# Performance work log

Measured on AMD Instinct MI355X. Metric: run time of the kernel, lower is better.

Reference implementation:

```python
"""One inference step of a hybrid decoder trunk (DEPTH layers, parallel head groups, Hymba-style).

Each layer:
  h = RMSNorm(x); proj = h @ w_in, whose columns are split between two head groups:
    (A) multi-scale causal pooling mixer: 4 channel groups with trailing windows 2/4/8/16
        (cumulative-sum form, mean over available positions minus the token itself),
        then a per-group linear map and a learned per-channel scale;
    (B) RWKV-7 time mixer: 16 heads of 64, token shift, data-dependent decay,
        generalised delta-rule matrix state S <- S diag(w) + (S a) b^T + v k^T, y = S r,
        per-head GroupNorm, r*k bonus term, output gate.
  x = x + concat(A, B) @ w_out
  x = x + SwiGLU(RMSNorm(x))
Final RMSNorm.

Inputs:
  x_prompt    (BATCH, SEQ, D_MODEL)          new sequences at positions 0..SEQ-1
  x_sample    (DEC_BATCH, DEC_SEQ, D_MODEL)  new tokens at positions PAST_LEN..PAST_LEN+DEC_SEQ-1
  state_pool  (DEPTH, DEC_BATCH, POOL_HIST, POOL_WIDTH)             last 15 pooling-mixer input rows
  state_shift (DEPTH, DEC_BATCH, SHIFT_WIDTH)                       last projected RWKV row (token shift)
  state_wkv   (DEPTH, DEC_BATCH, N_HEADS, HEAD_DIM, HEAD_DIM)       RWKV-7 matrix state [value, key]
  followed by the layer weights.
Outputs (tuple):
  y_prompt          (BATCH, SEQ, D_MODEL)
  y_sample          (DEC_BATCH, DEC_SEQ, D_MODEL)
  new_pool_prompt   (DEPTH, BATCH, POOL_HIST, POOL_WIDTH)
  new_shift_prompt  (DEPTH, BATCH, SHIFT_WIDTH)
  new_wkv_prompt    (DEPTH, BATCH, N_HEADS, HEAD_DIM, HEAD_DIM)
  new_pool_sample   (DEPTH, DEC_BATCH, POOL_HIST, POOL_WIDTH)
  new_shift_sample  (DEPTH, DEC_BATCH, SHIFT_WIDTH)
  new_wkv_sample    (DEPTH, DEC_BATCH, N_HEADS, HEAD_DIM, HEAD_DIM)
"""
import jax
import jax.numpy as jnp
from jax import lax

D_MODEL = 2048
BATCH = 4
SEQ = 2048
DEPTH = 1
DEC_BATCH = 128
DEC_SEQ = 1
PAST_LEN = 16384

MIX_WIDTH = D_MODEL
POOL_WIDTH = MIX_WIDTH // 2
RWKV_WIDTH = MIX_WIDTH - POOL_WIDTH
POOL_WINDOWS = (2, 4, 8, 16)
N_POOL_GROUPS = len(POOL_WINDOWS)
POOL_GROUP = POOL_WIDTH // N_POOL_GROUPS
POOL_HIST = max(POOL_WINDOWS) - 1
HEAD_DIM = 64
N_HEADS = RWKV_WIDTH // HEAD_DIM
DECAY_RANK = 64
AAA_RANK = 64
GATE_RANK = 160
SHIFT_WIDTH = 3 * RWKV_WIDTH + DECAY_RANK + AAA_RANK + GATE_RANK
PROJ_WIDTH = POOL_WIDTH + SHIFT_WIDTH
D_FF = ((8 * D_MODEL + 3 * 256 - 1) // (3 * 256)) * 256
RMS_EPS = 1e-6
GN_EPS = 64e-5
NORM_EPS_SQ = 1e-24


def rmsnorm(x, g):
    x32 = x.astype(jnp.float32)
    y = x32 * lax.rsqrt(jnp.mean(x32 * x32, axis=-1, keepdims=True) + RMS_EPS)
    return (y * g.astype(jnp.float32)).astype(x.dtype)


def pool_mixer(u, prev, start, w_pool, pool_scale):
    B, T, _ = u.shape
    full = jnp.concatenate([prev.astype(u.dtype), u], axis=1)
    cs = jnp.pad(jnp.cumsum(full.astype(jnp.float32), axis=1), ((0, 0), (1, 0), (0, 0)))
    pos = (start + jnp.arange(T)).astype(jnp.float32)
    end = POOL_HIST + 1
    means = []
    for g, w in enumerate(POOL_WINDOWS):
        c = slice(g * POOL_GROUP, (g + 1) * POOL_GROUP)
        s = cs[:, end:end + T, c] - cs[:, end - w:end - w + T, c]
        cnt = jnp.minimum(pos + 1.0, float(w))
        means.append(s / cnt[None, :, None])
    pooled = jnp.concatenate(means, axis=-1) - u.astype(jnp.float32)
    pooled = pooled.reshape(B, T, N_POOL_GROUPS, POOL_GROUP)
    out = jnp.einsum('btgc,gcd->btgd', pooled, w_pool.astype(jnp.float32))
    out = out.reshape(B, T, POOL_WIDTH) * pool_scale.astype(jnp.float32)
    return out, full[:, -POOL_HIST:]


def wkv_scan(state0, r, decay, k, v, aa, bb):
    def step(S, inp):
        r_t, w_t, k_t, v_t, a_t, b_t = inp
        Sa = jnp.einsum('bhvk,bhk->bhv', S, a_t)
        S = S * w_t[:, :, None, :] + Sa[..., None] * b_t[:, :, None, :] + v_t[..., None] * k_t[:, :, None, :]
        y = jnp.einsum('bhvk,bhk->bhv', S, r_t)
        return S, y
    xs = (jnp.moveaxis(r, 1, 0), jnp.moveaxis(decay, 1, 0), jnp.moveaxis(k, 1, 0),
          jnp.moveaxis(v, 1, 0), jnp.moveaxis(aa, 1, 0), jnp.moveaxis(bb, 1, 0))
    S, ys = lax.scan(step, state0, xs)
    return jnp.moveaxis(ys, 0, 1), S


def rwkv7_mixer(p, shift_prev, wkv_prev, mu_shift, w0, w2, a0, a2, g2, k_k, k_a, r_k, gn_w, gn_b):
    B, T, _ = p.shape
    C = RWKV_WIDTH
    f32 = jnp.float32
    p32 = p.astype(f32)
    p_prev = jnp.concatenate([shift_prev.astype(f32)[:, None, :], p32[:, :-1]], axis=1)
    pm = p32 + (p_prev - p32) * mu_shift.astype(f32)
    r = pm[..., :C]
    k = pm[..., C:2 * C]
    v = pm[..., 2 * C:3 * C]
    o = 3 * C
    wd = pm[..., o:o + DECAY_RANK]
    o = o + DECAY_RANK
    ad = pm[..., o:o + AAA_RANK]
    o = o + AAA_RANK
    gd = pm[..., o:o + GATE_RANK]
    w = -jax.nn.softplus(-(w0.astype(f32) + jnp.tanh(wd) @ w2.astype(f32))) - 0.5
    decay = jnp.exp(-jnp.exp(w))
    a = jax.nn.sigmoid(a0.astype(f32) + ad @ a2.astype(f32))
    gate = jax.nn.sigmoid(gd) @ g2.astype(f32)
    kk = (k * k_k.astype(f32)).reshape(B, T, N_HEADS, HEAD_DIM)
    kk = kk * lax.rsqrt(jnp.maximum(jnp.sum(kk * kk, axis=-1, keepdims=True), NORM_EPS_SQ))
    k = k * (1.0 + (a - 1.0) * k_a.astype(f32))
    rh = r.reshape(B, T, N_HEADS, HEAD_DIM)
    kh = k.reshape(B, T, N_HEADS, HEAD_DIM)
    vh = v.reshape(B, T, N_HEADS, HEAD_DIM)
    ah = a.reshape(B, T, N_HEADS, HEAD_DIM)
    dh = decay.reshape(B, T, N_HEADS, HEAD_DIM)
    y, wkv_new = wkv_scan(wkv_prev.astype(f32), rh, dh, kh, vh, -kk, kk * ah)
    mu = jnp.mean(y, axis=-1, keepdims=True)
    var = jnp.mean(jnp.square(y - mu), axis=-1, keepdims=True)
    yn = ((y - mu) * lax.rsqrt(var + GN_EPS)).reshape(B, T, C) * gn_w.astype(f32) + gn_b.astype(f32)
    bonus = jnp.sum(rh * kh * r_k.astype(f32), axis=-1, keepdims=True) * vh
    out = (yn + bonus.reshape(B, T, C)) * gate
    return out, p[:, -1], wkv_new


def mixer_block(x, pool_prev, shift_prev, wkv_prev, start, norm_mix, w_in, w_pool, pool_scale,
                mu_shift, w0, w2, a0, a2, g2, k_k, k_a, r_k, gn_w, gn_b, w_out):
    h = rmsnorm(x, norm_mix)
    proj = jnp.einsum('btd,de->bte', h, w_in)
    pool_out, pool_new = pool_mixer(proj[..., :POOL_WIDTH], pool_prev, start, w_pool, pool_scale)
    rwkv_out, shift_new, wkv_new = rwkv7_mixer(proj[..., POOL_WIDTH:], shift_prev, wkv_prev, mu_shift,
                                               w0, w2, a0, a2, g2, k_k, k_a, r_k, gn_w, gn_b)
    mix = jnp.concatenate([pool_out, rwkv_out], axis=-1).astype(x.dtype)
    x = x + jnp.einsum('btc,cd->btd', mix, w_out)
    return x, pool_new, shift_new, wkv_new.astype(wkv_prev.dtype)


def swiglu_ffn(x, norm_ffn, w_gate, w_up, w_down):
    h = rmsnorm(x, norm_ffn)
    u = jax.nn.silu(h @ w_gate) * (h @ w_up)
    return x + u @ w_down


def setup_inputs(seed: int = 0) -> dict:
    key = jax.random.key(seed)
    ks = list(jax.random.split(key, 32))

    def nrm(i, shape, scale):
        return scale * jax.random.normal(ks[i], shape, jnp.float32)

    C = RWKV_WIDTH
    n = jnp.arange(C, dtype=jnp.float32) / (C - 1)
    w0_base = -6.0 + 5.0 * n ** 0.85 + 0.5
    return {
        "x_prompt": nrm(0, (BATCH, SEQ, D_MODEL), 1.0),
        "x_sample": nrm(1, (DEC_BATCH, DEC_SEQ, D_MODEL), 1.0),
        "state_pool": nrm(2, (DEPTH, DEC_BATCH, POOL_HIST, POOL_WIDTH), 1.0),
        "state_shift": nrm(3, (DEPTH, DEC_BATCH, SHIFT_WIDTH), 1.0),
        "state_wkv": nrm(4, (DEPTH, DEC_BATCH, N_HEADS, HEAD_DIM, HEAD_DIM), 0.5),
        "norm_mix": 1.0 + nrm(5, (DEPTH, D_MODEL), 0.02),
        "w_in": nrm(6, (DEPTH, D_MODEL, PROJ_WIDTH), D_MODEL ** -0.5),
        "w_pool": nrm(7, (DEPTH, N_POOL_GROUPS, POOL_GROUP, POOL_GROUP), POOL_GROUP ** -0.5),
        "pool_scale": 1.0 + nrm(8, (DEPTH, POOL_WIDTH), 0.1),
        "mu_shift": jax.random.uniform(ks[9], (DEPTH, SHIFT_WIDTH), jnp.float32),
        "w0": w0_base[None, :] + nrm(10, (DEPTH, C), 0.1),
        "w2": nrm(11, (DEPTH, DECAY_RANK, C), 0.5 * DECAY_RANK ** -0.5),
        "a0": nrm(12, (DEPTH, C), 0.1),
        "a2": nrm(13, (DEPTH, AAA_RANK, C), AAA_RANK ** -0.5),
        "g2": nrm(14, (DEPTH, GATE_RANK, C), GATE_RANK ** -0.5),
        "k_k": 0.85 + nrm(15, (DEPTH, C), 0.02),
        "k_a": 1.0 + nrm(16, (DEPTH, C), 0.02),
        "r_k": nrm(17, (DEPTH, N_HEADS, HEAD_DIM), 0.1),
        "gn_w": 1.0 + nrm(18, (DEPTH, C), 0.02),
        "gn_b": nrm(19, (DEPTH, C), 0.02),
        "w_out": nrm(20, (DEPTH, MIX_WIDTH, D_MODEL), MIX_WIDTH ** -0.5),
        "norm_ffn": 1.0 + nrm(21, (DEPTH, D_MODEL), 0.02),
        "w_gate": nrm(22, (DEPTH, D_MODEL, D_FF), D_MODEL ** -0.5),
        "w_up": nrm(23, (DEPTH, D_MODEL, D_FF), D_MODEL ** -0.5),
        "w_down": nrm(24, (DEPTH, D_FF, D_MODEL), D_FF ** -0.5),
        "norm_final": 1.0 + nrm(25, (D_MODEL,), 0.02),
    }


def reference(x_prompt, x_sample, state_pool, state_shift, state_wkv, norm_mix, w_in, w_pool,
              pool_scale, mu_shift, w0, w2, a0, a2, g2, k_k, k_a, r_k, gn_w, gn_b, w_out,
              norm_ffn, w_gate, w_up, w_down, norm_final):
    def run_group(x, pool_st, shift_st, wkv_st, start):
        pools, shifts, wkvs = [], [], []
        for l in range(DEPTH):
            x, p_new, s_new, w_new = mixer_block(
                x, pool_st[l], shift_st[l], wkv_st[l], start, norm_mix[l], w_in[l], w_pool[l],
                pool_scale[l], mu_shift[l], w0[l], w2[l], a0[l], a2[l], g2[l], k_k[l], k_a[l],
                r_k[l], gn_w[l], gn_b[l], w_out[l])
            x = swiglu_ffn(x, norm_ffn[l], w_gate[l], w_up[l], w_down[l])
            pools.append(p_new)
            shifts.append(s_new)
            wkvs.append(w_new)
        return rmsnorm(x, norm_final), jnp.stack(pools), jnp.stack(shifts), jnp.stack(wkvs)

    B = x_prompt.shape[0]
    pool0 = jnp.zeros((DEPTH, B, POOL_HIST, POOL_WIDTH), x_prompt.dtype)
    shift0 = jnp.zeros((DEPTH, B, SHIFT_WIDTH), x_prompt.dtype)
    wkv0 = jnp.zeros((DEPTH, B, N_HEADS, HEAD_DIM, HEAD_DIM), state_wkv.dtype)
    y_prompt, new_pool_prompt, new_shift_prompt, new_wkv_prompt = run_group(x_prompt, pool0, shift0, wkv0, 0)
    y_sample, new_pool_sample, new_shift_sample, new_wkv_sample = run_group(
        x_sample, state_pool, state_shift, state_wkv, PAST_LEN)
    return (y_prompt, y_sample, new_pool_prompt, new_shift_prompt, new_wkv_prompt,
            new_pool_sample, new_shift_sample, new_wkv_sample)
```

## Files before the change

### kernel.hip

```cpp
#include <hip/hip_runtime.h>
#include <hip/hip_cooperative_groups.h>
#include <cstdio>
namespace cg = cooperative_groups;

#define LAS __attribute__((address_space(3)))
typedef unsigned short bf16_t;
typedef short bf16x8 __attribute__((ext_vector_type(8)));
typedef float f32x4 __attribute__((ext_vector_type(4)));
typedef float f32x2 __attribute__((ext_vector_type(2)));
typedef unsigned u32x4 __attribute__((ext_vector_type(4)));
typedef unsigned u32x2 __attribute__((ext_vector_type(2)));

constexpr int D = 2048, TT = 2048, MPR = 8192, MSA = 128, MV = 8320, MPAD = 8448;
constexpr int PW = 1024, SW = 3360, PJ = 4384, PJP = 4608, DFF = 5632, CW = 1024, NH = 16;
constexpr int NTHR = 512, LDS_BYTES = 131072 + 16, LDS_ST_OFF = 131072;
constexpr float RMS_EPS = 1e-6f, GN_EPS = 64e-5f;

constexpr size_t WS_WIN = 0;
constexpr size_t WS_WOUT = WS_WIN + (size_t)PJP * D * 2;
constexpr size_t WS_WGU = WS_WOUT + (size_t)D * D * 2;
constexpr size_t WS_WDN = WS_WGU + (size_t)2 * DFF * D * 2;
constexpr size_t WS_WPOOL = WS_WDN + (size_t)D * DFF * 2;
constexpr size_t WS_WLORA = WS_WPOOL + (size_t)4 * 256 * 256 * 2;
constexpr size_t WS_R1 = WS_WLORA + (size_t)3 * 1024 * 256 * 2;
constexpr size_t WS_PROJ = WS_R1 + (size_t)MPAD * D * 2;
constexpr size_t WS_A = WS_PROJ + (size_t)MPAD * PJP * 2;
constexpr size_t WS_GATE = WS_A + (size_t)MPAD * CW * 2;
constexpr size_t WS_MIX = WS_GATE + (size_t)MPAD * CW * 2;
constexpr size_t WS_ROWSQ = WS_MIX + (size_t)MPAD * D * 2;
constexpr size_t WS_BONUS = WS_ROWSQ + (size_t)2 * MPAD * 4;
constexpr size_t WS_BAR = WS_BONUS + (size_t)MV * NH * 4;
constexpr size_t WS_END = WS_BAR + 16384;
static_assert((size_t)MPAD * DFF * 2 <= (WS_MIX - WS_PROJ), "U must fit in proj+a+gate");
constexpr int XLD = 1792;
static_assert((size_t)MPAD * XLD * 2 <= (size_t)MPAD * D * 2, "X fits in WS_R1");
constexpr int KS6 = 8, KS8 = 11;
static_assert((size_t)KS6 * MSA * D * 4 <= (size_t)MPAD * CW * 2 && (size_t)KS8 * MSA * D * 4 <= (size_t)MPAD * D * 2, "partial buffers alias WS_A / WS_R1");

constexpr size_t OUT_Y = 0;
constexpr size_t OUT_POOLP = (size_t)MV * D;
constexpr size_t OUT_SHIFTP = OUT_POOLP + (size_t)4 * 15 * PW;
constexpr size_t OUT_WKVP = OUT_SHIFTP + (size_t)4 * SW;
constexpr size_t OUT_POOLS = OUT_WKVP + (size_t)4 * NH * 64 * 64;
constexpr size_t OUT_SHIFTS = OUT_POOLS + (size_t)MSA * 15 * PW;
constexpr size_t OUT_WKVS = OUT_SHIFTS + (size_t)MSA * SW;
constexpr size_t SCR_Y = 0;
constexpr size_t SCR_DEC = (size_t)MPR * CW;
static_assert(SCR_DEC + (size_t)MV * CW <= OUT_POOLP, "scratch must fit in the y region");

struct Params { const float* in[26]; float* out; unsigned char* ws; int multi; int phase; };

__device__ __forceinline__ float bf2f(unsigned b) { return __uint_as_float(b << 16); }
__device__ __forceinline__ unsigned f2bf(float f) { unsigned u = __float_as_uint(f); u += 0x7FFFu + ((u >> 16) & 1u); return u >> 16; }
__device__ __forceinline__ unsigned pk_bf16(float lo, float hi) { unsigned r; asm volatile("v_cvt_pk_bf16_f32 %0, %1, %2" : "=v"(r) : "v"(lo), "v"(hi)); return r; }
template <int CTRL> __device__ __forceinline__ float dpp(float x) { return __int_as_float(__builtin_amdgcn_update_dpp(0, __float_as_int(x), CTRL, 0xF, 0xF, true)); }
// ... 176 lines not shown
#pragma clang loop unroll(disable)
        for (int t = 0; t < nt; t += 2) {
            const bool last = (t == nt - 2);
            const char* a1 = cA + (size_t)(t + 1) * kstep;
            const char* a2 = last ? nA : cA + (size_t)(t + 2) * kstep; const char* b2 = last ? nB : cB + (size_t)(t + 2) * kstep;
            const char* a3 = a2 + kstep; const char* b3 = b2 + kstep;
            PG8_LDB(B0, 0, 0); PG8_SCHED; PG8_LDA(At, 0, 0); PG8_STAGE(PG8_SA(1, 1), a1 + hstepA, voffA);
            PG8_WAIT_L(8); PG8_BAR; PG8_WAIT_L(0); PG8_MMA(0, 0, At, B0); PG8_BAR; PG8_SCHED;
            PG8_LDB(B1, 0, 1); PG8_STAGE(PG8_SB(0, 0), b2, voffB);
            PG8_BAR; PG8_WAIT_L(0); PG8_MMA(0, 1, At, B1); PG8_BAR;
            PG8_LDA(At, 0, 1); PG8_STAGE(PG8_SA(0, 0), a2, voffA);
            PG8_BAR; PG8_WAIT_L(0); PG8_MMA(1, 0, At, B0); PG8_BAR; PG8_SCHED;
            PG8_STAGE(PG8_SB(0, 1), b2 + hstepB, voffB);
            PG8_WAIT_V(6); PG8_BAR; PG8_MMA(1, 1, At, B1); PG8_BAR;
            PG8_LDB(B0, 1, 0); PG8_SCHED; PG8_LDA(At, 1, 0); PG8_STAGE(PG8_SA(0, 1), a2 + hstepA, voffA);
            PG8_WAIT_L(8); PG8_BAR; PG8_WAIT_L(0); PG8_MMA(0, 0, At, B0); PG8_BAR; PG8_SCHED;
            PG8_LDB(B1, 1, 1); PG8_STAGE(PG8_SB(1, 0), b3, voffB);
            PG8_BAR; PG8_WAIT_L(0); PG8_MMA(0, 1, At, B1); PG8_BAR;
            PG8_LDA(At, 1, 1); PG8_STAGE(PG8_SA(1, 0), a3, voffA);
            PG8_BAR; PG8_WAIT_L(0); PG8_MMA(1, 0, At, B0); PG8_BAR; PG8_SCHED;
            PG8_STAGE(PG8_SB(1, 1), b3 + hstepB, voffB);
            PG8_WAIT_V(6); PG8_BAR; PG8_MMA(1, 1, At, B1); PG8_BAR;
        }
        E(acc, cur, wr, wc, fr, fq);
        if (!has_next) break;
#pragma unroll
        for (int a = 0; a < 2; ++a)
#pragma unroll
            for (int b = 0; b < 2; ++b)
#pragma unroll
                for (int m = 0; m < 4; ++m)
#pragma unroll
                    for (int n = 0; n < 2; ++n) acc[a][b][m][n] = (f32x4){0.f, 0.f, 0.f, 0.f};
        cur = nxt; cA = nA; cB = nB; ++ui;
    }
    PG8_WAIT_V(0);
    if (wr == 0) PG8_BAR;
    PG8_BAR;
#undef PG8_SA
#undef PG8_SB
#undef PG8_STAGE
#undef PG8_LDA
#undef PG8_LDB
#undef PG8_MMA
#undef PG8_WAIT_V
#undef PG8_WAIT_L
#undef PG8_BAR
#undef PG8_SCHED
}
}
using pg8::Unit;

template <int MODE> struct EpiBf16 {
    static constexpr bool PERM = true;
    bf16_t* O; int ldc; int coff; const float* vec;
    __device__ __forceinline__ void operator()(const f32x4 (&acc)[2][2][4][2], const Unit& u, int wr, int wc, int fr, int fq) const {
        const int row0 = u.pm * 256 + wr * 64 + fr, col0 = coff + u.pn * 256 + wc * 32 + 8 * fq;
#pragma unroll
        for (int bj = 0; bj < 2; ++bj) {
            const int c = col0 + bj * 128;
            f32x4 s0, s1;
            if (MODE == 0) { s0 = vec ? *(const f32x4*)(vec + c) : (f32x4){1.f, 1.f, 1.f, 1.f}; s1 = vec ? *(const f32x4*)(vec + c + 4) : (f32x4){1.f, 1.f, 1.f, 1.f}; }
            else { s0 = *(const f32x4*)(vec + c); s1 = *(const f32x4*)(vec + c + 4); }
#pragma unroll
            for (int ai = 0; ai < 2; ++ai)
#pragma unroll
                for (int m = 0; m < 4; ++m) {
                    f32x4 v0 = acc[ai][bj][m][0], v1 = acc[ai][bj][m][1];
                    if (MODE == 0) { v0 = v0 * s0; v1 = v1 * s1; }
                    else {
#pragma unroll
                        for (int j = 0; j < 4; ++j) { v0[j] = sigmoidf_(v0[j] + s0[j]); v1[j] = sigmoidf_(v1[j] + s1[j]); } }
                    u32x4 w; w.x = pk_bf16(v0[0], v0[1]); w.y = pk_bf16(v0[2], v0[3]); w.z = pk_bf16(v1[0], v1[1]); w.w = pk_bf16(v1[2], v1[3]);
                    *(u32x4*)(O + (size_t)(row0 + ai * 128 + m * 16) * ldc + c) = w;
                }
        }
    }
};
struct EpiP3 {
    static constexpr bool PERM = true;
    bf16_t* MixO; float* DecO; bf16_t* AO; bf16_t* GO; const float* pscale; const float* w0v; const float* a0v;
    __device__ __forceinline__ void operator()(const f32x4 (&acc)[2][2][4][2], const Unit& u, int wr, int wc, int fr, int fq) const {
        const bool pool = u.pn < 4; const int sgm = (u.pn - 4) >> 2;
        const int mode = pool ? 0 : (sgm == 0 ? 2 : (sgm == 1 ? 1 : 0)), ldc = pool ? D : CW;
        bf16_t* o0 = MixO; bf16_t* o1 = AO; bf16_t* o2 = GO; const float* v0 = pscale; const float* v1 = w0v; const float* v2 = a0v;
        asm volatile("" : "+s"(o0), "+s"(o1), "+s"(o2), "+s"(v0), "+s"(v1), "+s"(v2));
        bf16_t* Ob = pool ? o0 : (sgm == 1 ? o1 : o2); float* Of = DecO;
        const float* vec = pool ? v0 : (sgm == 0 ? v1 : (sgm == 1 ? v2 : (const float*)nullptr));
        const int row0 = u.pm * 256 + wr * 64 + fr, col0 = (pool ? u.pn * 256 : ((u.pn - 4) & 3) * 256) + wc * 32 + 8 * fq;
#pragma unroll
        for (int bj = 0; bj < 2; ++bj) {
            const int c = col0 + bj * 128;
            const f32x4 one = (f32x4){1.f, 1.f, 1.f, 1.f};
            const f32x4 s0 = vec ? *(const f32x4*)(vec + c) : one, s1 = vec ? *(const f32x4*)(vec + c + 4) : one;
#pragma unroll
            for (int ai = 0; ai < 2; ++ai)
#pragma unroll
                for (int m = 0; m < 4; ++m) {
                    const int row = row0 + ai * 128 + m * 16;
                    f32x4 v0 = acc[ai][bj][m][0], v1 = acc[ai][bj][m][1];
                    if (mode == 0) { v0 = v0 * s0; v1 = v1 * s1; }
                    else if (mode == 1) {
#pragma unroll
                        for (int j = 0; j < 4; ++j) { v0[j] = sigmoidf_(v0[j] + s0[j]); v1[j] = sigmoidf_(v1[j] + s1[j]); } }
                    else {
                        v0 = v0 + s0; v1 = v1 + s1;
#pragma unroll
                        for (int j = 0; j < 4; ++j) {
                            const float z0 = -v0[j], z1 = -v1[j];
                            const float sp0 = fmaxf(z0, 0.f) + __logf(1.0f + __expf(-fabsf(z0))), sp1 = fmaxf(z1, 0.f) + __logf(1.0f + __expf(-fabsf(z1)));
                            v0[j] = __expf(-__expf(-sp0 - 0.5f)); v1[j] = __expf(-__expf(-sp1 - 0.5f)); }
                    }
                    if (mode == 2) { if (row < MV) { float* p = Of + (size_t)row * ldc + c; *(f32x4*)p = v0; *(f32x4*)(p + 4) = v1; } }
                    else { u32x4 w; w.x = pk_bf16(v0[0], v0[1]); w.y = pk_bf16(v0[2], v0[3]); w.z = pk_bf16(v1[0], v1[1]); w.w = pk_bf16(v1[2], v1[3]);
                        *(u32x4*)(Ob + (size_t)row * ldc + c) = w; }
                }
        }
    }
};
struct EpiDecay {
    static constexpr bool PERM = false;
    float* O; const float* w0;
    __device__ __forceinline__ void operator()(const f32x4 (&acc)[2][2][4][2], const Unit& u, int wr, int wc, int fr, int fq) const {
        const int row0 = u.pm * 256 + wr * 64 + fr, col0 = u.pn * 256 + wc * 32 + 4 * fq;
#pragma unroll
        for (int bj = 0; bj < 2; ++bj)
#pragma unroll
            for (int n = 0; n < 2; ++n) {
                const int c = col0 + bj * 128 + n * 16; const f32x4 b = *(const f32x4*)(w0 + c);
#pragma unroll
                for (int ai = 0; ai < 2; ++ai)
#pragma unroll
                    for (int m = 0; m < 4; ++m) {
                        const int row = row0 + ai * 128 + m * 16; f32x4 v = acc[ai][bj][m][n] + b, o;
#pragma unroll
                        for (int j = 0; j < 4; ++j) { const float z = -v[j]; const float sp = fmaxf(z, 0.f) + __logf(1.0f + __expf(-fabsf(z))); o[j] = __expf(-__expf(-sp - 0.5f)); }
                        if (row < MV) *(f32x4*)(O + (size_t)row * CW + c) = o;
                    }
            }
    }
};
struct EpiOut {
    static constexpr bool PERM = false;
    const float* xp; const float* xs; float* out; bf16_t* h2; const float* g; float* rowsq;
    __device__ __forceinline__ void operator()(const f32x4 (&acc)[2][2][4][2], const Unit& u, int wr, int wc, int fr, int fq) const {
        const int row0 = u.pm * 256 + wr * 64 + fr, col0 = u.pn * 256 + wc * 32 + 4 * fq;
#pragma unroll
        for (int ai = 0; ai < 2; ++ai)
#pragma unroll
            for (int m = 0; m < 4; ++m) {
                const int row = row0 + ai * 128 + m * 16; const bool ok = row < MV;
                const float* xr = row < MPR ? xp + (size_t)row * D : xs + (size_t)(ok ? row - MPR : 0) * D;
                float s = 0.f;
#pragma unroll
                for (int bj = 0; bj < 2; ++bj)
#pragma unroll
                    for (int n = 0; n < 2; ++n) {
                        const int c = col0 + bj * 128 + n * 16;
                        f32x4 x1 = acc[ai][bj][m][n];
                        if (ok) { x1 = x1 + *(const f32x4*)(xr + c); *(f32x4*)(out + (size_t)row * D + c) = x1; }
                        s += (x1[0] * x1[0] + x1[1] * x1[1]) + (x1[2] * x1[2] + x1[3] * x1[3]);
                        const f32x4 gg = *(const f32x4*)(g + c); const f32x4 hv = x1 * gg;
                        u32x2 w; w.x = pk_bf16(hv[0], hv[1]); w.y = pk_bf16(hv[2], hv[3]);
                        *(u32x2*)(h2 + (size_t)row * D + c) = w;
                    }
                s += __shfl_xor(s, 16); s += __shfl_xor(s, 32);
                if (ok && fq == 0) unsafeAtomicAdd(rowsq + row, s);
            }
    }
};
struct EpiGU {
    static constexpr bool PERM = true;
    bf16_t* U; const float* rowsq;
    __device__ __forceinline__ void operator()(const f32x4 (&acc)[2][2][4][2], const Unit& u, int wr, int wc, int fr, int fq) const {
        const int row0 = u.pm * 256 + wr * 64 + fr, col0 = u.pn * 128 + wc * 32 + 8 * fq;
#pragma unroll
        for (int ai = 0; ai < 2; ++ai)
#pragma unroll
            for (int m = 0; m < 4; ++m) {
                const int row = row0 + ai * 128 + m * 16;
                const float rstd = rsqrtf(rowsq[row] * (1.0f / D) + RMS_EPS);
                f32x4 o[2];
#pragma unroll
                for (int n = 0; n < 2; ++n)
#pragma unroll
                    for (int j = 0; j < 4; ++j) { const float gt = acc[ai][0][m][n][j] * rstd, up = acc[ai][1][m][n][j] * rstd; o[n][j] = gt * sigmoidf_(gt) * up; }
                u32x4 w; w.x = pk_bf16(o[0][0], o[0][1]); w.y = pk_bf16(o[0][2], o[0][3]); w.z = pk_bf16(o[1][0], o[1][1]); w.w = pk_bf16(o[1][2], o[1][3]);
                *(u32x4*)(U + (size_t)row * DFF + col0) = w;
            }
    }
};
struct EpiDown {
    static constexpr bool PERM = false;
    float* out;
    __device__ __forceinline__ void operator()(const f32x4 (&acc)[2][2][4][2], const Unit& u, int wr, int wc, int fr, int fq) const {
        const int row0 = u.pm * 256 + wr * 64 + fr, col0 = u.pn * 256 + wc * 32 + 4 * fq;
#pragma unroll
        for (int ai = 0; ai < 2; ++ai)
#pragma unroll
            for (int m = 0; m < 4; ++m) {
                const int row = row0 + ai * 128 + m * 16;
#pragma unroll
                for (int bj = 0; bj < 2; ++bj)
#pragma unroll
                    for (int n = 0; n < 2; ++n) {
                        const int c = col0 + bj * 128 + n * 16; float* p = out + (size_t)row * D + c;
                        *(f32x4*)p = acc[ai][bj][m][n] + *(const f32x4*)p;
                    }
            }
    }
};
struct EpiPartial {
    static constexpr bool PERM = false;
    float* buf;
    __device__ __forceinline__ void operator()(const f32x4 (&acc)[2][2][4][2], const Unit& u, int wr, int wc, int fr, int fq) const {
        const int col0 = u.pn * 256 + wc * 32 + 4 * fq;
#pragma unroll
        for (int m = 0; m < 4; ++m) {
            const int lrow = wr * 64 + m * 16 + fr;
            float* p = buf + ((size_t)u.ks * MSA + lrow) * D + col0;
#pragma unroll
            for (int bj = 0; bj < 2; ++bj)
#pragma unroll
                for (int n = 0; n < 2; ++n) *(f32x4*)(p + bj * 128 + n * 16) = acc[0][bj][m][n];
        }
    }
};

template <int RM> __device__ __forceinline__ int rowmap(int n) { return RM == 0 ? n : (RM == 1 ? ((n >> 7) * 256 + (n & 127)) : ((n >> 7) * 256 + 128 + (n & 127))); }
template <int RM>
__device__ __forceinline__ void transpose_bf16(const float* src, int Ksrc, int Nsrc, int ld, bf16_t* dst, int Kdst, int Ndst, int rot, int vgw, int gws) {
    const int lane = threadIdx.x & 63, gw = (vgw + rot) % gws;
    const int nn = Ndst / 64, ntile = nn * (Kdst / 64);
    for (int t = gw; t < ntile; t += gws) {
        const int k0 = (t / nn) * 64, n = (t % nn) * 64 + lane;
        const bool nok = n < Nsrc;
// ... 32 lines not shown
#pragma unroll
        for (int j = 0; j < W; ++j) { sx += ux[i + j]; sy += uy[i + j]; }
        const float inv = 1.0f / (float)(t + 1 < W ? t + 1 : W);
        const float px = sx * inv - ux[i + W - 1], py = sy * inv - uy[i + W - 1];
        *(unsigned*)(pooled + (size_t)(b * TT + t) * XLD + c) = pk_bf16(px, py);
    }
}

__global__ void __launch_bounds__(NTHR) hymba_fwd(Params P) {
    extern __shared__ __attribute__((aligned(16))) unsigned char lds_raw[];
    LAS unsigned char* lds = (LAS unsigned char*)lds_raw;
    const int G = gridDim.x, bid = blockIdx.x, gthreads = G * NTHR, gwaves = G * 8;
#define PHASE_IDS int tid = threadIdx.x; asm volatile("" : "+v"(tid)); const int lane = tid & 63, wave = tid >> 6, gtid = bid * NTHR + tid, gwave = bid * 8 + wave; (void)lane; (void)wave; (void)gtid; (void)gwave;
    unsigned char* ws = P.ws; float* out = P.out;
    const float* x_prompt = P.in[0]; const float* x_sample = P.in[1]; const float* state_pool = P.in[2]; const float* state_shift = P.in[3]; const float* state_wkv = P.in[4];
    const float* norm_mix = P.in[5]; const float* w_in = P.in[6]; const float* w_pool = P.in[7]; const float* pool_scale = P.in[8]; const float* mu_shift = P.in[9];
    const float* w0 = P.in[10]; const float* w2 = P.in[11]; const float* a0 = P.in[12]; const float* a2 = P.in[13]; const float* g2 = P.in[14];
    const float* k_k = P.in[15]; const float* k_a = P.in[16]; const float* r_k = P.in[17]; const float* gn_w = P.in[18]; const float* gn_b = P.in[19];
    const float* w_out = P.in[20]; const float* norm_ffn = P.in[21]; const float* w_gate = P.in[22]; const float* w_up = P.in[23]; const float* w_down = P.in[24]; const float* norm_final = P.in[25];
    bf16_t* WinT = (bf16_t*)(ws + WS_WIN); bf16_t* WoutT = (bf16_t*)(ws + WS_WOUT); bf16_t* WguT = (bf16_t*)(ws + WS_WGU); bf16_t* WdnT = (bf16_t*)(ws + WS_WDN);
    bf16_t* WpoolT = (bf16_t*)(ws + WS_WPOOL); bf16_t* WloraT = (bf16_t*)(ws + WS_WLORA);
    bf16_t* Hb = (bf16_t*)(ws + WS_R1); bf16_t* Xb = (bf16_t*)(ws + WS_R1); bf16_t* H2 = (bf16_t*)(ws + WS_R1);
    bf16_t* Proj = (bf16_t*)(ws + WS_PROJ); bf16_t* Ub = (bf16_t*)(ws + WS_PROJ); bf16_t* Ab = (bf16_t*)(ws + WS_A); bf16_t* Gb = (bf16_t*)(ws + WS_GATE);
    bf16_t* Mix = (bf16_t*)(ws + WS_MIX); float* rowsq1 = (float*)(ws + WS_ROWSQ); float* Bonus = (float*)(ws + WS_BONUS);
    unsigned* barctr = (unsigned*)(ws + WS_BAR);
    float* Yb = out + SCR_Y; float* Dec = out + SCR_DEC;
    float* Part6 = (float*)(ws + WS_A);
    float* Part8 = (float*)(ws + WS_R1);
    { LAS unsigned* st0 = (LAS unsigned*)(lds + LDS_ST_OFF); if (threadIdx.x < 2) st0[threadIdx.x] = 0u; }
    __syncthreads();
    const XcdBarrier xbar = xcd_barrier_post(barctr, (volatile LAS unsigned*)(lds + LDS_ST_OFF));
#ifndef P3SEL
#define P3SEL 15
#endif
#ifndef PHASE_MASK
#define PHASE_MASK 0x3ff
#endif
#define IN(k) (((PHASE_MASK >> (k)) & 1) && (!P.multi || P.phase == (k)))
#define SEAM() do { if (!P.multi) xcd_barrier(xbar); } while (0)

    if (IN(0)) {
        PHASE_IDS
        transpose_bf16<0>(w_in, D, PJ, PJ, WinT, D, PJP, 0, gwave, gwaves);
        transpose_bf16<0>(w_out, D, D, D, WoutT, D, D, 256, gwave, gwaves);
        for (int g = 0; g < 4; ++g) transpose_bf16<0>(w_pool + (size_t)g * 65536, 256, 256, 256, WpoolT + (size_t)g * 65536, 256, 256, 1280 + g * 16, gwave, gwaves);
        transpose_bf16<0>(w2, 64, CW, CW, WloraT, 256, CW, 1344, gwave, gwaves);
        transpose_bf16<0>(a2, 64, CW, CW, WloraT + (size_t)CW * 256, 256, CW, 1408, gwave, gwaves);
        transpose_bf16<0>(g2, 160, CW, CW, WloraT + (size_t)2 * CW * 256, 256, CW, 1472, gwave, gwaves);
        for (int i = gtid; i < MPAD; i += gthreads) rowsq1[i] = 0.f;
        for (int m = gwave; m < MPAD; m += gwaves) {
            bf16_t* hr = Hb + (size_t)m * D;
            if (m < MV) {
                const float* xr = m < MPR ? x_prompt + (size_t)m * D : x_sample + (size_t)(m - MPR) * D;
                f32x4 v[8]; float s = 0.f;
#pragma unroll
                for (int i = 0; i < 8; ++i) v[i] = *(const f32x4*)(xr + (i * 64 + lane) * 4);
#pragma unroll
                for (int i = 0; i < 8; ++i) s += (v[i][0] * v[i][0] + v[i][1] * v[i][1]) + (v[i][2] * v[i][2] + v[i][3] * v[i][3]);
                s = wsum(s); const float rstd = rsqrtf(s * (1.0f / D) + RMS_EPS);
#pragma unroll
                for (int i = 0; i < 8; ++i) { const int c = (i * 64 + lane) * 4; const f32x4 gg = *(const f32x4*)(norm_mix + c); const f32x4 o = v[i] * rstd * gg;
                    u32x2 w; w.x = pk_bf16(o[0], o[1]); w.y = pk_bf16(o[2], o[3]); *(u32x2*)(hr + c) = w; }
            } else {
#pragma unroll
                for (int i = 0; i < 8; ++i) *(u32x2*)(hr + (i * 64 + lane) * 4) = (u32x2){0u, 0u};
            }
        }
    }
    if (P.multi == 2) cg::this_grid().sync();
    SEAM();

    if (IN(1)) {
// ... 104 lines not shown
                        __builtin_amdgcn_sched_barrier(0);
                        const f32x2 pa = pkfma_(S2[3], hi2(a1), pkfma_(S2[2], lo2(a1), pkfma_(S2[1], hi2(a0), pkmul_(S2[0], lo2(a0)))));
                        const f32x2 py = pkfma_(S2[3], hi2(w1_), pkfma_(S2[2], lo2(w1_), pkfma_(S2[1], hi2(w0_), pkmul_(S2[0], lo2(w0_)))));
                        float da = pa[0] + pa[1], dy = py[0] + py[1];
                        da = red8(da); dy = red8(dy);
                        const float y = dy + da * sc_[0] + vv_ * sc_[1];
                        { f32x2 dab, vvb; dab[0] = da; dab[1] = da; vvb[0] = vv_; vvb[1] = vv_;
                          S2[0] = pkfma_b(lo2(k0), vvb, pkfma_b(lo2(b0), dab, pkmul_(S2[0], lo2(d0)))); S2[1] = pkfma_b(hi2(k0), vvb, pkfma_b(hi2(b0), dab, pkmul_(S2[1], hi2(d0))));
                          S2[2] = pkfma_b(lo2(k1), vvb, pkfma_b(lo2(b1), dab, pkmul_(S2[2], lo2(d1)))); S2[3] = pkfma_b(hi2(k1), vvb, pkfma_b(hi2(b1), dab, pkmul_(S2[3], hi2(d1)))); }
                        const float sh = __int_as_float(__builtin_amdgcn_update_dpp(__float_as_int(y), __float_as_int(yacc), 0x111, 0xF, 0xF, false));
                        yacc = first8 ? y : sh;
                        if ((st & 7) == 7) yp[(size_t)(blk * TB + (st - 7)) * CW] = yacc;
                        a0 = av0; a1 = av1; b0 = bv0; b1 = bv1; d0 = dw0; d1 = dw1; k0 = kt0; k1 = kt1; w0_ = wr0; w1_ = wr1; vv_ = vv; sc_ = sc;
                        av0 = nav0; av1 = nav1; bv0 = nbv0; bv1 = nbv1; dw0 = ndw0; dw1 = ndw1; kt0 = nkt0; kt1 = nkt1; wr0 = nwr0; wr1 = nwr1; vv = nvv; sc = nsc;
                        asm volatile("" ::: "memory");
                    }
#undef LDSTEP
                    WG_BAR();
              }
              __builtin_amdgcn_s_setprio(0);
              float* so = out + OUT_WKVP + ((size_t)(b * NH + h) * 64 + q * 16 + crow) * 64 + kq * 8;
              *(f32x4*)so = (f32x4){S2[0][0], S2[0][1], S2[1][0], S2[1][1]}; *(f32x4*)(so + 4) = (f32x4){S2[2][0], S2[2][1], S2[3][0], S2[3][1]};
            } else if (wv == 4 || wv == 5) {
              constexpr int CT_PER = 5632, CT_ALL = 3 * CT_PER;
              float cvv[32]; int ctile = unit * 2 + (wv - 4), cph = 0;
#define CONV_LOAD16(P0_) do { if (ctile < CT_ALL) { const int m_ = ctile / CT_PER, r_ = ctile - m_ * CT_PER; const float* sp_; unsigned ld_; \
                    if (m_ < 2) { sp_ = (m_ == 0 ? w_gate : w_up) + (size_t)((r_ / 88) * 32) * DFF + (r_ % 88) * 64; ld_ = DFF; } \
                    else { sp_ = w_down + (size_t)((r_ >> 5) * 32) * D + (r_ & 31) * 64; ld_ = D; } \
                    _Pragma("unroll") for (int j_ = (P0_); j_ < (P0_) + 16; ++j_) cvv[j_] = sp_[(unsigned)j_ * ld_ + lane]; } } while (0)
#define CONV_STORE() do { if (ctile < CT_ALL) { const int m_ = ctile / CT_PER, r_ = ctile - m_ * CT_PER; bf16_t* dp_; \
                    if (m_ < 2) { const int k0_ = (r_ / 88) * 32, n_ = (r_ % 88) * 64 + lane; dp_ = WguT + (size_t)((n_ >> 7) * 256 + (m_ == 1 ? 128 : 0) + (n_ & 127)) * D + k0_; } \
                    else { const int k0_ = (r_ >> 5) * 32, n_ = (r_ & 31) * 64 + lane; dp_ = WdnT + (size_t)n_ * DFF + k0_; } \
                    _Pragma("unroll") for (int q8_ = 0; q8_ < 4; ++q8_) { u32x4 w_; w_.x = pk_bf16(cvv[q8_ * 8 + 0], cvv[q8_ * 8 + 1]); w_.y = pk_bf16(cvv[q8_ * 8 + 2], cvv[q8_ * 8 + 3]); \
                        w_.z = pk_bf16(cvv[q8_ * 8 + 4], cvv[q8_ * 8 + 5]); w_.w = pk_bf16(cvv[q8_ * 8 + 6], cvv[q8_ * 8 + 7]); *(u32x4*)(dp_ + q8_ * 8) = w_; } \
                    ctile += 512; } } while (0)
              WG_BAR();
              for (int blk = 0; blk < TT / TB; ++blk) {
                if (cph == 0) CONV_LOAD16(0); else if (cph == 1) CONV_LOAD16(16); else CONV_STORE();
                cph = cph == 2 ? 0 : cph + 1;
                WG_BAR();
              }
              while (ctile < CT_ALL) {
                if (cph <= 0) CONV_LOAD16(0);
                if (cph <= 1) CONV_LOAD16(16);
                CONV_STORE(); cph = 0;
              }
#undef CONV_LOAD16
#undef CONV_STORE
            } else {
              const int pw = (wv & 1) + ((wv >> 2) << 1), ch = h * 64 + lane;
              const float c_kk = k_k[ch], c_ka = k_a[ch], c_rk = r_k[ch], mu_r = mu_shift[ch], mu_k = mu_shift[CW + ch], mu_v = mu_shift[2 * CW + ch];
              const bf16_t* pbase = Proj + (size_t)(b * TT) * PJP + PW + h * 64; const float* dbase = Dec + (size_t)(b * TT) * CW + h * 64; const bf16_t* abase = Ab + (size_t)(b * TT) * CW + h * 64;
              constexpr int PD = 4;
              unsigned short rr[PD][NPS + 1], kr_[PD][NPS + 1], vr[PD][NPS + 1], aa[PD][NPS]; float dd[PD][NPS];
#define SCAN_LOAD(blk, SET) do { const int t0_ = (blk) * TB + pw * NPS; \
// ... 123 lines not shown
                const int c = (i * 64 + lane) * 4; f32x4 x1 = *(const f32x4*)(x_sample + (size_t)r * D + c);
#pragma unroll
                for (int ks = 0; ks < KS6; ++ks) x1 = x1 + *(const f32x4*)(Part6 + ((size_t)ks * MSA + r) * D + c);
                *(f32x4*)(out + (size_t)row * D + c) = x1;
                s += (x1[0] * x1[0] + x1[1] * x1[1]) + (x1[2] * x1[2] + x1[3] * x1[3]);
                const f32x4 hv = x1 * *(const f32x4*)(norm_ffn + c);
                u32x2 w; w.x = pk_bf16(hv[0], hv[1]); w.y = pk_bf16(hv[2], hv[3]); *(u32x2*)(H2 + (size_t)row * D + c) = w;
            }
            s = wsum(s); if (lane == 0) rowsq1[row] = s;
        }
    }
    SEAM();

    if (IN(7)) {
        PHASE_IDS
        pg8::Gemm g{H2, WguT, D, D, D}; pg8::StaticOrder S; S.init(MPAD, 2 * DFF, G, bid);
        EpiGU E{Ub, rowsq1};
        pg8::gemm_phase(lds, g, S, E);
    }
    SEAM();

    if (IN(8)) {
        PHASE_IDS
        { pg8::Gemm g{Ub, WdnT, DFF, DFF, DFF}; pg8::StaticOrder S; S.init(MPR, D, G, bid);
          EpiDown E{out}; pg8::gemm_phase(lds, g, S, E); }
        { pg8::Gemm g{Ub, WdnT, DFF, DFF, 512}; pg8::SplitKOrder S{8, KS8, 32, 512, G, bid};
          EpiPartial E{Part8}; pg8::gemm_phase(lds, g, S, E); }
    }
    SEAM();

    if (IN(9)) {
        PHASE_IDS
        for (int row = gwave; row < MV; row += gwaves) {
            float* p = out + (size_t)row * D; f32x4 v[8]; float s = 0.f;
#pragma unroll
            for (int i = 0; i < 8; ++i) v[i] = *(const f32x4*)(p + (i * 64 + lane) * 4);
            if (row >= MPR) {
#pragma unroll
                for (int i = 0; i < 8; ++i)
#pragma unroll
                    for (int ks = 0; ks < KS8; ++ks) v[i] = v[i] + *(const f32x4*)(Part8 + ((size_t)ks * MSA + (row - MPR)) * D + (i * 64 + lane) * 4);
            }
#pragma unroll
            for (int i = 0; i < 8; ++i) s += (v[i][0] * v[i][0] + v[i][1] * v[i][1]) + (v[i][2] * v[i][2] + v[i][3] * v[i][3]);
            s = wsum(s); const float rstd = rsqrtf(s * (1.0f / D) + RMS_EPS);
#pragma unroll
            for (int i = 0; i < 8; ++i) { const int c = (i * 64 + lane) * 4; *(f32x4*)(p + c) = v[i] * rstd * *(const f32x4*)(norm_final + c); }
        }
    }
#undef IN
#undef SEAM
}

#ifndef HY_MULTI
#define HY_MULTI 0
#endif
// ... 1 lines not shown
#define HY_REP 0
#endif
extern "C" void kernel_launch(void* const* d_in, const int* in_sizes, int n_in, void* d_out, int out_size, void* d_ws, size_t ws_size, hipStream_t stream) {
    static int grid = 0;
    if (grid == 0) {
        if (n_in != 26 || ws_size < WS_END) { fprintf(stderr, "kernel_launch: need 26 inputs and >= %zu bytes of workspace (got %d, %zu)\n", (size_t)WS_END, n_in, ws_size); grid = -1; return; }
        int dev = 0, cus = 0, per_cu = 0;
        hipGetDevice(&dev); hipDeviceGetAttribute(&cus, hipDeviceAttributeMultiprocessorCount, dev);
        if (hipFuncSetAttribute((const void*)hymba_fwd, hipFuncAttributeMaxDynamicSharedMemorySize, LDS_BYTES) != hipSuccess) { fprintf(stderr, "kernel_launch: hipFuncSetAttribute failed\n"); grid = -1; return; }
        if (hipOccupancyMaxActiveBlocksPerMultiprocessor(&per_cu, (const void*)hymba_fwd, NTHR, LDS_BYTES) != hipSuccess || per_cu < 1) { fprintf(stderr, "kernel_launch: occupancy query says %d\n", per_cu); per_cu = 1; }
        (void)hipGetLastError();
        grid = cus;
        if (grid > 256) grid = 256;
    }
    if (grid < 0) return;
    Params p{};
    for (int i = 0; i < 26; ++i) p.in[i] = (const float*)d_in[i];
    p.out = (float*)d_out; p.ws = (unsigned char*)d_ws;
#if HY_MULTI
    p.multi = 1;
    for (int ph = 0; ph < 10; ++ph) { p.phase = ph; for (int r = 0; r < ((HY_REP >> ph) & 1) + 1; ++r) hipLaunchKernelGGL(hymba_fwd, dim3(grid), dim3(NTHR), LDS_BYTES, stream, p); }
#else
    p.multi = 0; p.phase = 0;
    hipMemsetAsync((char*)d_ws + WS_BAR, 0, 16384, stream);
    void* args[] = {&p};
    hipError_t e = hipLaunchCooperativeKernel((const void*)hymba_fwd, dim3(grid), dim3(NTHR), args, LDS_BYTES, stream);
    if (e != hipSuccess) fprintf(stderr, "cooperative launch failed: %s (grid %d)\n", hipGetErrorString(e), grid);
#endif
}
```

Baseline: 1.326 ms.

## Fuse final RMSNorm into down-proj epilogue via per-row-block atomic counters

The down-projection GEMM epilogue for prompt rows now adds the residual, accumulates row sums of squares with atomics, waits on a per-row-block counter until every column tile is done, and then writes the final RMS-normalised output directly. This removes the separate final-norm pass over the prompt rows, which re-read and re-wrote the whole fp32 output. The w_out transpose is also moved from phase 0 into the background weight-conversion waves. The risks are spin-waits inside a GEMM phase, which depend on all tiles of a row block being co-resident (hence the G==256 guard), and a timeout break that could give wrong results.

```diff
diff --git a/kernel.hip b/kernel.hip
--- a/kernel.hip
+++ b/kernel.hip
@@ -30,7 +30,8 @@
 constexpr size_t WS_ROWSQ = WS_MIX + (size_t)MPAD * D * 2;
 constexpr size_t WS_BONUS = WS_ROWSQ + (size_t)2 * MPAD * 4;
 constexpr size_t WS_BAR = WS_BONUS + (size_t)MV * NH * 4;
-constexpr size_t WS_END = WS_BAR + 16384;
+constexpr size_t WS_PCNT = WS_BAR + 16384;
+constexpr size_t WS_END = WS_PCNT + 8192;
 static_assert((size_t)MPAD * DFF * 2 <= (WS_MIX - WS_PROJ), "U must fit in proj+a+gate");
 constexpr int XLD = 1792;
 static_assert((size_t)MPAD * XLD * 2 <= (size_t)MPAD * D * 2, "X fits in WS_R1");
@@ -253,7 +254,7 @@
             PG8_STAGE(PG8_SB(1, 1), b3 + hstepB, voffB);
             PG8_WAIT_V(6); PG8_BAR; PG8_MMA(1, 1, At, B1); PG8_BAR;
         }
-        E(acc, cur, wr, wc, fr, fq);
+        if constexpr (!Epi::AFTER_DRAIN) E(acc, cur, wr, wc, fr, fq);
         if (!has_next) break;
 #pragma unroll
         for (int a = 0; a < 2; ++a)
@@ -268,6 +269,7 @@
     PG8_WAIT_V(0);
     if (wr == 0) PG8_BAR;
     PG8_BAR;
+    if constexpr (Epi::AFTER_DRAIN) E(acc, cur, wr, wc, fr, fq);
 #undef PG8_SA
 #undef PG8_SB
 #undef PG8_STAGE
@@ -283,7 +285,7 @@
 using pg8::Unit;
 
 template <int MODE> struct EpiBf16 {
-    static constexpr bool PERM = true;
+    static constexpr bool PERM = true, AFTER_DRAIN = false;
     bf16_t* O; int ldc; int coff; const float* vec;
     __device__ __forceinline__ void operator()(const f32x4 (&acc)[2][2][4][2], const Unit& u, int wr, int wc, int fr, int fq) const {
         const int row0 = u.pm * 256 + wr * 64 + fr, col0 = coff + u.pn * 256 + wc * 32 + 8 * fq;
@@ -309,7 +311,7 @@
     }
 };
 struct EpiP3 {
-    static constexpr bool PERM = true;
+    static constexpr bool PERM = true, AFTER_DRAIN = false;
     bf16_t* MixO; float* DecO; bf16_t* AO; bf16_t* GO; const float* pscale; const float* w0v; const float* a0v;
     __device__ __forceinline__ void operator()(const f32x4 (&acc)[2][2][4][2], const Unit& u, int wr, int wc, int fr, int fq) const {
         const bool pool = u.pn < 4; const int sgm = (u.pn - 4) >> 2;
@@ -350,7 +352,7 @@
     }
 };
 struct EpiDecay {
-    static constexpr bool PERM = false;
+    static constexpr bool PERM = false, AFTER_DRAIN = false;
     float* O; const float* w0;
     __device__ __forceinline__ void operator()(const f32x4 (&acc)[2][2][4][2], const Unit& u, int wr, int wc, int fr, int fq) const {
         const int row0 = u.pm * 256 + wr * 64 + fr, col0 = u.pn * 256 + wc * 32 + 4 * fq;
@@ -372,7 +374,7 @@
     }
 };
 struct EpiOut {
-    static constexpr bool PERM = false;
+    static constexpr bool PERM = false, AFTER_DRAIN = false;
     const float* xp; const float* xs; float* out; bf16_t* h2; const float* g; float* rowsq;
     __device__ __forceinline__ void operator()(const f32x4 (&acc)[2][2][4][2], const Unit& u, int wr, int wc, int fr, int fq) const {
         const int row0 = u.pm * 256 + wr * 64 + fr, col0 = u.pn * 256 + wc * 32 + 4 * fq;
@@ -401,7 +403,7 @@
     }
 };
 struct EpiGU {
-    static constexpr bool PERM = true;
+    static constexpr bool PERM = true, AFTER_DRAIN = false;
     bf16_t* U; const float* rowsq;
     __device__ __forceinline__ void operator()(const f32x4 (&acc)[2][2][4][2], const Unit& u, int wr, int wc, int fr, int fq) const {
         const int row0 = u.pm * 256 + wr * 64 + fr, col0 = u.pn * 128 + wc * 32 + 8 * fq;
@@ -422,7 +424,7 @@
     }
 };
 struct EpiDown {
-    static constexpr bool PERM = false;
+    static constexpr bool PERM = false, AFTER_DRAIN = false;
     float* out;
     __device__ __forceinline__ void operator()(const f32x4 (&acc)[2][2][4][2], const Unit& u, int wr, int wc, int fr, int fq) const {
         const int row0 = u.pm * 256 + wr * 64 + fr, col0 = u.pn * 256 + wc * 32 + 4 * fq;
@@ -441,8 +443,48 @@
             }
     }
 };
+struct EpiDownNorm {
+    static constexpr bool PERM = false, AFTER_DRAIN = true;
+    float* out; float* rowsq; unsigned* cnt; const float* g;
+    __device__ __forceinline__ void operator()(f32x4 (&acc)[2][2][4][2], const Unit& u, int wr, int wc, int fr, int fq) const {
+        const int row0 = u.pm * 256 + wr * 64 + fr, col0 = u.pn * 256 + wc * 32 + 4 * fq;
+        float chk = 0.f;
+#pragma unroll
+        for (int ai = 0; ai < 2; ++ai)
+#pragma unroll
+            for (int m = 0; m < 4; ++m) {
+                const int row = row0 + ai * 128 + m * 16; float s = 0.f;
+#pragma unroll
+                for (int bj = 0; bj < 2; ++bj)
+#pragma unroll
+                    for (int n = 0; n < 2; ++n) {
+                        const f32x4 x2 = acc[ai][bj][m][n] + *(const f32x4*)(out + (size_t)row * D + col0 + bj * 128 + n * 16); acc[ai][bj][m][n] = x2;
+                        s += (x2[0] * x2[0] + x2[1] * x2[1]) + (x2[2] * x2[2] + x2[3] * x2[3]);
+                    }
+                s += __shfl_xor(s, 16); s += __shfl_xor(s, 32);
+                if (fq == 0) chk += unsafeAtomicAdd(rowsq + row, s);
+            }
+        asm volatile("s_waitcnt vmcnt(0)" :: "v"(chk) : "memory");
+        unsigned* pc = cnt + 64 * u.pm;
+        if ((threadIdx.x & 63) == 0) __hip_atomic_fetch_add(pc, 1u, __ATOMIC_RELAXED, __HIP_MEMORY_SCOPE_AGENT);
+        { unsigned spins = 0; while (__hip_atomic_load(pc, __ATOMIC_RELAXED, __HIP_MEMORY_SCOPE_AGENT) < 64u) { __builtin_amdgcn_s_sleep(2); if (++spins > (1u << 22)) break; } }
+        __builtin_amdgcn_fence(__ATOMIC_ACQUIRE, "agent");
+        asm volatile("s_waitcnt vmcnt(0)" ::: "memory");
+#pragma unroll
+        for (int ai = 0; ai < 2; ++ai)
+#pragma unroll
+            for (int m = 0; m < 4; ++m) {
+                const int row = row0 + ai * 128 + m * 16;
+                const float rstd = rsqrtf(__hip_atomic_load(rowsq + row, __ATOMIC_RELAXED, __HIP_MEMORY_SCOPE_AGENT) * (1.0f / D) + RMS_EPS);
+#pragma unroll
+                for (int bj = 0; bj < 2; ++bj)
+#pragma unroll
+                    for (int n = 0; n < 2; ++n) { const int c = col0 + bj * 128 + n * 16; *(f32x4*)(out + (size_t)row * D + c) = acc[ai][bj][m][n] * rstd * *(const f32x4*)(g + c); }
+            }
+    }
+};
 struct EpiPartial {
-    static constexpr bool PERM = false;
+    static constexpr bool PERM = false, AFTER_DRAIN = false;
     float* buf;
     __device__ __forceinline__ void operator()(const f32x4 (&acc)[2][2][4][2], const Unit& u, int wr, int wc, int fr, int fq) const {
         const int col0 = u.pn * 256 + wc * 32 + 4 * fq;
@@ -521,7 +563,7 @@
     bf16_t* WpoolT = (bf16_t*)(ws + WS_WPOOL); bf16_t* WloraT = (bf16_t*)(ws + WS_WLORA);
     bf16_t* Hb = (bf16_t*)(ws + WS_R1); bf16_t* Xb = (bf16_t*)(ws + WS_R1); bf16_t* H2 = (bf16_t*)(ws + WS_R1);
     bf16_t* Proj = (bf16_t*)(ws + WS_PROJ); bf16_t* Ub = (bf16_t*)(ws + WS_PROJ); bf16_t* Ab = (bf16_t*)(ws + WS_A); bf16_t* Gb = (bf16_t*)(ws + WS_GATE);
-    bf16_t* Mix = (bf16_t*)(ws + WS_MIX); float* rowsq1 = (float*)(ws + WS_ROWSQ); float* Bonus = (float*)(ws + WS_BONUS);
+    bf16_t* Mix = (bf16_t*)(ws + WS_MIX); float* rowsq1 = (float*)(ws + WS_ROWSQ); float* rowsq2 = rowsq1 + MPAD; unsigned* pcnt = (unsigned*)(ws + WS_PCNT); float* Bonus = (float*)(ws + WS_BONUS);
     unsigned* barctr = (unsigned*)(ws + WS_BAR);
     float* Yb = out + SCR_Y; float* Dec = out + SCR_DEC;
     float* Part6 = (float*)(ws + WS_A);
@@ -541,12 +583,11 @@
     if (IN(0)) {
         PHASE_IDS
         transpose_bf16<0>(w_in, D, PJ, PJ, WinT, D, PJP, 0, gwave, gwaves);
-        transpose_bf16<0>(w_out, D, D, D, WoutT, D, D, 256, gwave, gwaves);
         for (int g = 0; g < 4; ++g) transpose_bf16<0>(w_pool + (size_t)g * 65536, 256, 256, 256, WpoolT + (size_t)g * 65536, 256, 256, 1280 + g * 16, gwave, gwaves);
         transpose_bf16<0>(w2, 64, CW, CW, WloraT, 256, CW, 1344, gwave, gwaves);
         transpose_bf16<0>(a2, 64, CW, CW, WloraT + (size_t)CW * 256, 256, CW, 1408, gwave, gwaves);
         transpose_bf16<0>(g2, 160, CW, CW, WloraT + (size_t)2 * CW * 256, 256, CW, 1472, gwave, gwaves);
-        for (int i = gtid; i < MPAD; i += gthreads) rowsq1[i] = 0.f;
+        for (int i = gtid; i < 2 * MPAD; i += gthreads) rowsq1[i] = 0.f;
         for (int m = gwave; m < MPAD; m += gwaves) {
             bf16_t* hr = Hb + (size_t)m * D;
             if (m < MV) {
@@ -697,15 +738,15 @@
               float* so = out + OUT_WKVP + ((size_t)(b * NH + h) * 64 + q * 16 + crow) * 64 + kq * 8;
               *(f32x4*)so = (f32x4){S2[0][0], S2[0][1], S2[1][0], S2[1][1]}; *(f32x4*)(so + 4) = (f32x4){S2[2][0], S2[2][1], S2[3][0], S2[3][1]};
             } else if (wv == 4 || wv == 5) {
-              constexpr int CT_PER = 5632, CT_ALL = 3 * CT_PER;
+              constexpr int CT_PER = 5632, CT_ALL = 3 * CT_PER + 2048;
               float cvv[32]; int ctile = unit * 2 + (wv - 4), cph = 0;
 #define CONV_LOAD16(P0_) do { if (ctile < CT_ALL) { const int m_ = ctile / CT_PER, r_ = ctile - m_ * CT_PER; const float* sp_; unsigned ld_; \
                     if (m_ < 2) { sp_ = (m_ == 0 ? w_gate : w_up) + (size_t)((r_ / 88) * 32) * DFF + (r_ % 88) * 64; ld_ = DFF; } \
-                    else { sp_ = w_down + (size_t)((r_ >> 5) * 32) * D + (r_ & 31) * 64; ld_ = D; } \
+                    else { sp_ = (m_ == 2 ? w_down : w_out) + (size_t)((r_ >> 5) * 32) * D + (r_ & 31) * 64; ld_ = D; } \
                     _Pragma("unroll") for (int j_ = (P0_); j_ < (P0_) + 16; ++j_) cvv[j_] = sp_[(unsigned)j_ * ld_ + lane]; } } while (0)
 #define CONV_STORE() do { if (ctile < CT_ALL) { const int m_ = ctile / CT_PER, r_ = ctile - m_ * CT_PER; bf16_t* dp_; \
                     if (m_ < 2) { const int k0_ = (r_ / 88) * 32, n_ = (r_ % 88) * 64 + lane; dp_ = WguT + (size_t)((n_ >> 7) * 256 + (m_ == 1 ? 128 : 0) + (n_ & 127)) * D + k0_; } \
-                    else { const int k0_ = (r_ >> 5) * 32, n_ = (r_ & 31) * 64 + lane; dp_ = WdnT + (size_t)n_ * DFF + k0_; } \
+                    else { const int k0_ = (r_ >> 5) * 32, n_ = (r_ & 31) * 64 + lane; dp_ = m_ == 2 ? WdnT + (size_t)n_ * DFF + k0_ : WoutT + (size_t)n_ * D + k0_; } \
                     _Pragma("unroll") for (int q8_ = 0; q8_ < 4; ++q8_) { u32x4 w_; w_.x = pk_bf16(cvv[q8_ * 8 + 0], cvv[q8_ * 8 + 1]); w_.y = pk_bf16(cvv[q8_ * 8 + 2], cvv[q8_ * 8 + 3]); \
                         w_.z = pk_bf16(cvv[q8_ * 8 + 4], cvv[q8_ * 8 + 5]); w_.w = pk_bf16(cvv[q8_ * 8 + 6], cvv[q8_ * 8 + 7]); *(u32x4*)(dp_ + q8_ * 8) = w_; } \
                     ctile += 512; } } while (0)
@@ -875,7 +916,9 @@
 
     if (IN(8)) {
         PHASE_IDS
-        { pg8::Gemm g{Ub, WdnT, DFF, DFF, DFF}; pg8::StaticOrder S; S.init(MPR, D, G, bid);
+        if (G == 256) { pg8::Gemm g{Ub, WdnT, DFF, DFF, DFF}; pg8::StaticOrder S; S.init(MPR, D, G, bid);
+          EpiDownNorm E{out, rowsq2, pcnt, norm_final}; pg8::gemm_phase(lds, g, S, E); }
+        else { pg8::Gemm g{Ub, WdnT, DFF, DFF, DFF}; pg8::StaticOrder S; S.init(MPR, D, G, bid);
           EpiDown E{out}; pg8::gemm_phase(lds, g, S, E); }
         { pg8::Gemm g{Ub, WdnT, DFF, DFF, 512}; pg8::SplitKOrder S{8, KS8, 32, 512, G, bid};
           EpiPartial E{Part8}; pg8::gemm_phase(lds, g, S, E); }
@@ -884,7 +927,7 @@
 
     if (IN(9)) {
         PHASE_IDS
-        for (int row = gwave; row < MV; row += gwaves) {
+        for (int row = (G == 256 ? MPR : 0) + gwave; row < MV; row += gwaves) {
             float* p = out + (size_t)row * D; f32x4 v[8]; float s = 0.f;
 #pragma unroll
             for (int i = 0; i < 8; ++i) v[i] = *(const f32x4*)(p + (i * 64 + lane) * 4);
@@ -932,7 +975,7 @@
     for (int ph = 0; ph < 10; ++ph) { p.phase = ph; for (int r = 0; r < ((HY_REP >> ph) & 1) + 1; ++r) hipLaunchKernelGGL(hymba_fwd, dim3(grid), dim3(NTHR), LDS_BYTES, stream, p); }
 #else
     p.multi = 0; p.phase = 0;
-    hipMemsetAsync((char*)d_ws + WS_BAR, 0, 16384, stream);
+    hipMemsetAsync((char*)d_ws + WS_BAR, 0, 16384 + 8192, stream);
     void* args[] = {&p};
     hipError_t e = hipLaunchCooperativeKernel((const void*)hymba_fwd, dim3(grid), dim3(NTHR), args, LDS_BYTES, stream);
     if (e != hipSuccess) fprintf(stderr, "cooperative launch failed: %s (grid %d)\n", hipGetErrorString(e), grid);
```

New measurement: 1.303 ms. No clear change (-1.7%).
